# Kernel tuning notes

Hardware: AMD Instinct MI355X
Metric: run time of the kernel (lower is better)

## Reference

```python
"""Hybrid bidirectional encoder layer (parallel head groups, Hymba-style).

Per layer (sandwich RMSNorm around every sub-layer, Conformer macaron FFNs):
  x = x + 0.5 * post1(SwiGLU_1(pre1(x)))
  h = pre_mix(x); z = h @ w_in           (one combined input projection)
     z -> [pool channels | q | k | v]
     mixer A: multi-scale centred pooling (windows 2,4,8,16), minus token,
              per-group linear map, per-channel scale      -> (B,S,POOL_DIM)
     mixer B: dilated sliding-window attention, 3 head groups with
              (window, dilation) = (128,1),(512,4),(2048,16), ALiBi bias,
              group outputs weighted by their softmax denominators
                                                            -> (B,S,ATTN_DIM)
  x = x + post_mix(concat(A, B) @ w_out)
  x = x + 0.5 * post2(SwiGLU_2(pre2(x)))
Input x: (BATCH, SEQ, D_MODEL) float32; output: (BATCH, SEQ, D_MODEL).
All per-layer weights carry a leading DEPTH axis.
"""
import math
import jax, jax.numpy as jnp
from jax import lax
import numpy as np

D_MODEL = 1024
BATCH = 8
SEQ = 8192
DEPTH = 1

HEAD_DIM = 64
POOL_WINDOWS = (2, 4, 8, 16)
POOL_GROUP_DIM = D_MODEL // 16
POOL_DIM = len(POOL_WINDOWS) * POOL_GROUP_DIM
ATTN_GROUPS = ((128, 1), (512, 4), (2048, 16))
N_ATTN_HEADS = (D_MODEL - POOL_DIM) // HEAD_DIM
HEADS_PER_GROUP = N_ATTN_HEADS // len(ATTN_GROUPS)
ATTN_DIM = N_ATTN_HEADS * HEAD_DIM
D_MIX = POOL_DIM + ATTN_DIM
D_IN = POOL_DIM + 3 * ATTN_DIM
D_FF = 64 * int(math.ceil(8 * D_MODEL / (3 * 64)))
RMS_EPS = 1e-6


def alibi_slopes():
    s = np.array([2.0 ** (-8.0 * (i + 1) / N_ATTN_HEADS) for i in range(N_ATTN_HEADS)], np.float32)
    return jnp.asarray(s)


def rmsnorm(x, g):
    xf = x.astype(jnp.float32)
    y = xf * lax.rsqrt(jnp.mean(xf * xf, axis=-1, keepdims=True) + RMS_EPS)
    return (y * g.astype(jnp.float32)).astype(x.dtype)


def swiglu(h, w_gate, w_up, w_down):
    return (jax.nn.silu(h @ w_gate) * (h @ w_up)) @ w_down


def pool_mixer(u, w_lin, scale):
    """u: (B,S,POOL_DIM). Centred mean over [t - w/2, t + w/2) (boundary-clipped,
    divided by actual count) minus the token, per-group linear, per-channel scale."""
    B, S, _ = u.shape
    G = len(POOL_WINDOWS)
    uf = u.astype(jnp.float32).reshape(B, S, G, POOL_GROUP_DIM)
    csum = jnp.concatenate([jnp.zeros((B, 1, G, POOL_GROUP_DIM), jnp.float32),
                            jnp.cumsum(uf, axis=1)], axis=1)
    t = jnp.arange(S)
    outs = []
    for g, w in enumerate(POOL_WINDOWS):
        lo = jnp.clip(t - w // 2, 0, S)
        hi = jnp.clip(t - w // 2 + w, 0, S)
        cg = csum[:, :, g]
        win_sum = jnp.take(cg, hi, axis=1) - jnp.take(cg, lo, axis=1)
        mean = win_sum / (hi - lo).astype(jnp.float32)[None, :, None]
        outs.append(mean - uf[:, :, g])
    y = jnp.stack(outs, axis=2).astype(u.dtype)
    y = jnp.einsum('bsgc,gce->bsge', y, w_lin)
    return y.reshape(B, S, POOL_DIM) * scale


def dilated_window_attention(q, k, v, window, dilation, slopes):
    """q,k,v: (B,S,H,Dh). Each query t attends to t + j*dilation for
    |j| <= (window/2)/dilation (both sides, plus itself), keys gathered by stride
    via the residue-class reshape; banded blocks of size n_side. ALiBi bias
    -m_h * |t - s|. Returns normalised output (B,S,H,Dh) and log-denominator (B,S,H)."""
    B, S, H, Dh = q.shape
    n_side = (window // 2) // dilation
    blk = n_side
    L = S // dilation
    nb = -(-L // blk)
    Lp = nb * blk

    def to_sub(a):
        return a.reshape(B, L, dilation, H, Dh).transpose(0, 2, 1, 3, 4).reshape(B * dilation, L, H, Dh)

    def windows(a):
        a = jnp.pad(to_sub(a), ((0, 0), (blk, Lp - L + blk), (0, 0), (0, 0)))
        a = a.reshape(-1, nb + 2, blk, H, Dh)
        return jnp.concatenate([a[:, :-2], a[:, 1:-1], a[:, 2:]], axis=2)

    qs = jnp.pad(to_sub(q), ((0, 0), (0, Lp - L), (0, 0), (0, 0))).reshape(-1, nb, blk, H, Dh)
    kw, vw = windows(k), windows(v)

    rel = jnp.arange(3 * blk)[None, :] - blk - jnp.arange(blk)[:, None]
    key_idx = (jnp.arange(nb)[:, None] - 1) * blk + jnp.arange(3 * blk)[None, :]
    valid = (jnp.abs(rel) <= n_side)[None] & ((key_idx >= 0) & (key_idx < L))[:, None, :]
    dist = (jnp.abs(rel) * dilation).astype(jnp.float32)
    bias = -slopes.astype(jnp.float32)[:, None, None] * dist[None]

    s = jnp.einsum('znqhd,znkhd->znhqk', qs, kw).astype(jnp.float32) * (Dh ** -0.5)
    s = jnp.where(valid[None, :, None], s + bias[None, None], -jnp.inf)
    m = jnp.max(s, axis=-1, keepdims=True)
    p = jnp.exp(s - m)
    den = jnp.sum(p, axis=-1)
    o = jnp.einsum('znhqk,znkhd->znqhd', p, vw.astype(jnp.float32))
    den_t = jnp.swapaxes(den, 2, 3)
    o = o / den_t[..., None]
    lse = jnp.swapaxes(m[..., 0], 2, 3) + jnp.log(den_t)

    def from_sub(a):
        a = a.reshape((B, dilation, Lp) + a.shape[3:])[:, :, :L]
        a = jnp.swapaxes(a, 1, 2)
        return a.reshape((B, S) + a.shape[3:])

    return from_sub(o), from_sub(lse)


def attention_mixer(q, k, v):
    """q,k,v: (B,S,N_ATTN_HEADS,HEAD_DIM) -> (B,S,ATTN_DIM)."""
    B, S = q.shape[:2]
    slopes = alibi_slopes()
    outs, lses = [], []
    for gi, (window, dilation) in enumerate(ATTN_GROUPS):
        hs = slice(gi * HEADS_PER_GROUP, (gi + 1) * HEADS_PER_GROUP)
        o, lse = dilated_window_attention(q[:, :, hs], k[:, :, hs], v[:, :, hs],
                                          window, dilation, slopes[hs])
        outs.append(o)
        lses.append(lse)
    alpha = jax.nn.softmax(jnp.stack(lses, axis=0), axis=0)
    o = jnp.concatenate([outs[g] * alpha[g][..., None] for g in range(len(ATTN_GROUPS))], axis=2)
    return o.reshape(B, S, ATTN_DIM).astype(q.dtype)


def setup_inputs(seed: int = 0) -> dict:
    key = jax.random.key(seed)
    ks = jax.random.split(key, 20)
    f32 = jnp.float32

    def nrm(k, shape, fan_in):
        return jax.random.normal(k, shape, f32) * (fan_in ** -0.5)

    def gain(k, n):
        return 1.0 + 0.02 * jax.random.normal(k, (DEPTH, n), f32)

    return {
        "x": jax.random.normal(ks[0], (BATCH, SEQ, D_MODEL), f32),
        "g_ffn1_pre": gain(ks[1], D_MODEL),
        "w1_gate": nrm(ks[2], (DEPTH, D_MODEL, D_FF), D_MODEL),
        "w1_up": nrm(ks[3], (DEPTH, D_MODEL, D_FF), D_MODEL),
        "w1_down": nrm(ks[4], (DEPTH, D_FF, D_MODEL), D_FF),
        "g_ffn1_post": gain(ks[5], D_MODEL),
        "g_mix_pre": gain(ks[6], D_MODEL),
        "w_in": nrm(ks[7], (DEPTH, D_MODEL, D_IN), D_MODEL),
        "w_pool_lin": nrm(ks[8], (DEPTH, len(POOL_WINDOWS), POOL_GROUP_DIM, POOL_GROUP_DIM), POOL_GROUP_DIM),
        "pool_scale": gain(ks[9], POOL_DIM),
        "w_out": nrm(ks[10], (DEPTH, D_MIX, D_MODEL), D_MIX),
        "g_mix_post": gain(ks[11], D_MODEL),
        "g_ffn2_pre": gain(ks[12], D_MODEL),
        "w2_gate": nrm(ks[13], (DEPTH, D_MODEL, D_FF), D_MODEL),
        "w2_up": nrm(ks[14], (DEPTH, D_MODEL, D_FF), D_MODEL),
        "w2_down": nrm(ks[15], (DEPTH, D_FF, D_MODEL), D_FF),
        "g_ffn2_post": gain(ks[16], D_MODEL),
    }


def reference(x, g_ffn1_pre, w1_gate, w1_up, w1_down, g_ffn1_post, g_mix_pre, w_in,
              w_pool_lin, pool_scale, w_out, g_mix_post, g_ffn2_pre, w2_gate, w2_up,
              w2_down, g_ffn2_post):
    B, S, _ = x.shape
    for l in range(DEPTH):
        x = x + 0.5 * rmsnorm(swiglu(rmsnorm(x, g_ffn1_pre[l]), w1_gate[l], w1_up[l], w1_down[l]),
                              g_ffn1_post[l])
        h = rmsnorm(x, g_mix_pre[l])
        z = h @ w_in[l]
        u = z[..., :POOL_DIM]
        qkv = z[..., POOL_DIM:].reshape(B, S, 3, N_ATTN_HEADS, HEAD_DIM)
        a_pool = pool_mixer(u, w_pool_lin[l], pool_scale[l])
        a_attn = attention_mixer(qkv[:, :, 0], qkv[:, :, 1], qkv[:, :, 2])
        mix = jnp.concatenate([a_pool.astype(x.dtype), a_attn.astype(x.dtype)], axis=-1) @ w_out[l]
        x = x + rmsnorm(mix, g_mix_post[l])
        x = x + 0.5 * rmsnorm(swiglu(rmsnorm(x, g_ffn2_pre[l]), w2_gate[l], w2_up[l], w2_down[l]),
                              g_ffn2_post[l])
    return x
```

## Files before the change

kernel.hip:

```cpp
#include <hip/hip_runtime.h>
#include <hip/hip_cooperative_groups.h>
#include <cstdio>
#include <cstdint>
namespace cg = cooperative_groups;

#define LAS __attribute__((address_space(3)))
typedef unsigned short bf16_t;
typedef short bf16x8 __attribute__((ext_vector_type(8)));
typedef short s16x4 __attribute__((ext_vector_type(4)));
typedef float f32x4 __attribute__((ext_vector_type(4)));
typedef float f32x2 __attribute__((ext_vector_type(2)));
typedef unsigned u32x4 __attribute__((ext_vector_type(4)));
typedef unsigned u32x2 __attribute__((ext_vector_type(2)));
typedef __bf16 bf16v2 __attribute__((ext_vector_type(2)));

constexpr int BATCH = 8, SEQ = 8192, DM = 1024, MROWS = BATCH * SEQ;
constexpr int DFF = 2752, DFFP = 2816;
constexpr int NGU = 2 * DFFP;
constexpr int DIN = 2560, NHEAD = 12;
constexpr int QOFF = 256, KOFF_Z = 1024, VOFF_Z = 1792;
constexpr float RMS_EPS = 1e-6f;

constexpr size_t MiB = 1u << 20;
constexpr size_t WS_WGU1 = 0, WS_WD1 = 12 * MiB, WS_WIN = 18 * MiB, WS_WOUT = 24 * MiB, WS_WGU2 = 26 * MiB, WS_WD2 = 38 * MiB, WS_WLT = 44 * MiB;
constexpr size_t WS_LSE = 45 * MiB;
constexpr size_t WS_H = 64 * MiB;
constexpr size_t WS_Y = 192 * MiB;
constexpr size_t WS_A = 320 * MiB;
constexpr size_t WS_END = 672 * MiB;
static_assert((size_t)NGU * DM * 2 <= 12 * MiB && (size_t)DM * DFFP * 2 <= 6 * MiB && (size_t)DIN * DM * 2 <= 6 * MiB, "weight map");

__device__ __forceinline__ unsigned pk_bf16(float lo, float hi) { f32x2 v = {lo, hi}; bf16v2 c = __builtin_convertvector(v, bf16v2); return __builtin_bit_cast(unsigned, c); }
__device__ __forceinline__ float bf_lo(unsigned u) { return __uint_as_float(u << 16); }
__device__ __forceinline__ float bf_hi(unsigned u) { return __uint_as_float(u & 0xffff0000u); }
__device__ __forceinline__ float wave_sum(float v) {
#pragma unroll
    for (int o = 1; o < 64; o <<= 1) v += __shfl_xor(v, o);
    return v;
}

namespace pg8 {
constexpr int BM = 256, BK = 64, HALF = 128, HTB = HALF * BK * 2, STAGE_BYTES = 8 * HTB, NXCD = 8, WGM = 8;
__host__ __device__ __forceinline__ int lds_byte(int r, int c) { const int st = (r >> 4) * 2 + (c >> 5), rr = r & 15, cc = c & 31, ob = rr * 64 + cc * 2; return st * 1024 + (ob ^ (((ob >> 9) & 1) << 5)); }
__host__ __device__ __forceinline__ void stage_rc(int b, int& R, int& C) { const int st = b / 1024, sb = b % 1024, swz = sb ^ (((sb >> 9) & 1) << 5); R = (st >> 1) * 16 + swz / 64; C = (st & 1) * 32 + (swz % 64) / 2; }
__host__ __device__ __forceinline__ int perm32(int rho) { const int n = rho >> 4, i = rho & 15; return 8 * (i >> 2) + 4 * n + (i & 3); }

struct Unit { int pm, pn; };
struct Gemm { const bf16_t* A; const bf16_t* Bt; int M, N, K; };

struct StaticOrder {
    int nM, nN, nwg, G, c;
    __host__ __device__ void init(int M, int N, int G_, int c_) { nM = M / BM; nN = N / BM; nwg = nM * nN; G = G_; c = c_; }
    __host__ __device__ bool next(int i, Unit& u) const {
        const long L = (long)i * G + c; if (L >= nwg) return false;
        int wgid = (int)L; { const int q = nwg / NXCD, r = nwg % NXCD, xcd = wgid % NXCD, off = wgid / NXCD; wgid = (xcd < r ? xcd * (q + 1) : r * (q + 1) + (xcd - r) * q) + off; }
        const int nig = WGM * nN, gid = wgid / nig, fm = gid * WGM, gsz = (nM - fm) < WGM ? (nM - fm) : WGM;
        u.pm = fm + ((wgid % nig) % gsz); u.pn = (wgid % nig) / gsz; return true;
    }
    __device__ __forceinline__ void a_ready(const Unit&) const {}
    __device__ __forceinline__ void done(const Unit&) const {}
};

struct EpiBf16 {
    static constexpr bool PERM = true, AFTER_DRAIN = false;
    bf16_t* O; int ldc;
    __device__ __forceinline__ void operator()(const f32x4 (&acc)[2][2][4][2], const Unit& u, int wr, int wc, int fr, int fq) const {
        const int row0 = u.pm * BM + wr * 64 + fr; const int col0 = u.pn * BM + wc * 32 + 8 * fq;
#pragma unroll
        for (int ai = 0; ai < 2; ++ai)
#pragma unroll
            for (int m = 0; m < 4; ++m) { bf16_t* rowp = O + (size_t)(row0 + ai * HALF + m * 16) * ldc + col0;
#pragma unroll
                for (int bj = 0; bj < 2; ++bj) { const f32x4 v0 = acc[ai][bj][m][0], v1 = acc[ai][bj][m][1];
                    u32x4 w; w.x = pk_bf16(v0[0], v0[1]); w.y = pk_bf16(v0[2], v0[3]); w.z = pk_bf16(v1[0], v1[1]); w.w = pk_bf16(v1[2], v1[3]);
                    *(u32x4*)(rowp + bj * HALF) = w; } }
    }
};
__device__ __forceinline__ float silu_mul(float g, float u) { const float e = __builtin_amdgcn_exp2f(g * -1.44269504089f); return g * __builtin_amdgcn_rcpf(1.0f + e) * u; }
struct EpiSwiGLU {
    static constexpr bool PERM = true, AFTER_DRAIN = false;
    bf16_t* O; int ldc;
    __device__ __forceinline__ void operator()(const f32x4 (&acc)[2][2][4][2], const Unit& u, int wr, int wc, int fr, int fq) const {
        const int row0 = u.pm * BM + wr * 64 + fr; const int col0 = u.pn * HALF + wc * 32 + 8 * fq;
#pragma unroll
        for (int ai = 0; ai < 2; ++ai)
#pragma unroll
            for (int m = 0; m < 4; ++m) { bf16_t* rowp = O + (size_t)(row0 + ai * HALF + m * 16) * ldc + col0;
                const f32x4 g0 = acc[ai][0][m][0], g1 = acc[ai][0][m][1], u0 = acc[ai][1][m][0], u1 = acc[ai][1][m][1];
                u32x4 w; w.x = pk_bf16(silu_mul(g0[0], u0[0]), silu_mul(g0[1], u0[1])); w.y = pk_bf16(silu_mul(g0[2], u0[2]), silu_mul(g0[3], u0[3]));
                w.z = pk_bf16(silu_mul(g1[0], u1[0]), silu_mul(g1[1], u1[1])); w.w = pk_bf16(silu_mul(g1[2], u1[2]), silu_mul(g1[3], u1[3]));
                *(u32x4*)rowp = w; }
    }
};

template <class Epi, class Sched, bool ALIGN_EPI = false, bool SP2 = false>
__device__ __forceinline__ void gemm_phase(LAS unsigned char* lds, const Gemm g, const Sched& S, const Epi& E) {
    const int tid = threadIdx.x, wid = __builtin_amdgcn_readfirstlane(tid >> 6), lane = tid & 63, wr = wid >> 2, wc = wid & 3, fr = lane & 15, fq = lane >> 4;
    const int K = g.K, nt = K / BK;
    unsigned voffA[2], voffB[2];
#pragma unroll
    for (int i = 0; i < 2; ++i) { int R, C; stage_rc(tid * 16 + i * 8192, R, C); const int Rb = Epi::PERM ? ((R & ~31) + perm32(R & 31)) : R;
        voffA[i] = (unsigned)(R * K + C) * 2u; voffB[i] = (unsigned)(Rb * K + C) * 2u; }
    const size_t kstep = (size_t)(BK * 2);
    const size_t hstep = (size_t)HALF * K * 2;
    const size_t tstep = 2 * hstep;
    const unsigned ldsw = (unsigned)wid * 1024u;
    const int aoff = lds_byte(wr * 64 + fr, fq * 8), boff = lds_byte(wc * 32 + fr, fq * 8);
#define PG8_SA(b, h) (((b) * 2 + (h)) * HTB)
#define PG8_SB(b, h) ((4 + (b) * 2 + (h)) * HTB)
#define PG8_STAGE(bufoff, gbase, voff) do { _Pragma("unroll") for (int _i = 0; _i < 2; ++_i) \
        __builtin_amdgcn_global_load_lds((const unsigned*)((const char*)(gbase) + (voff)[_i]), (LAS unsigned*)(lds + (bufoff) + ldsw + _i * 8192), 16, 0, 0); } while (0)
#define PG8_LDA(dst, b, h) do { _Pragma("unroll") for (int m = 0; m < 4; ++m) _Pragma("unroll") for (int k = 0; k < 2; ++k) dst[m][k] = *(const LAS bf16x8*)(lds + PG8_SA(b, h) + aoff + m * 2048 + k * 1024); } while (0)
#define PG8_LDB(dst, b, h) do { _Pragma("unroll") for (int n = 0; n < 2; ++n) _Pragma("unroll") for (int k = 0; k < 2; ++k) dst[n][k] = *(const LAS bf16x8*)(lds + PG8_SB(b, h) + boff + n * 2048 + k * 1024); } while (0)
#define PG8_MMA(ai, bj, At, Bt) do { __builtin_amdgcn_s_setprio(1); _Pragma("unroll") for (int m = 0; m < 4; ++m) _Pragma("unroll") for (int n = 0; n < 2; ++n) _Pragma("unroll") for (int k = 0; k < 2; ++k) \
        acc[ai][bj][m][n] = __builtin_amdgcn_mfma_f32_16x16x32_bf16(Bt[n][k], At[m][k], acc[ai][bj][m][n], 0, 0, 0); __builtin_amdgcn_s_setprio(0); } while (0)
#define PG8_WAIT_V(n) asm volatile("s_waitcnt vmcnt(" #n ")" ::: "memory")
#define PG8_WAIT_L(n) asm volatile("s_waitcnt lgkmcnt(" #n ")" ::: "memory")
#define PG8_BAR __builtin_amdgcn_s_barrier()
#define PG8_SCHED __builtin_amdgcn_sched_barrier(0)
    Unit cur, nxt; int ui = 0;
    if (!S.next(0, cur)) return;
    f32x4 acc[2][2][4][2];
#pragma unroll
    for (int a = 0; a < 2; ++a)
#pragma unroll
        for (int b = 0; b < 2; ++b)
#pragma unroll
            for (int m = 0; m < 4; ++m)
#pragma unroll
                for (int n = 0; n < 2; ++n) acc[a][b][m][n] = (f32x4){0.f, 0.f, 0.f, 0.f};
    bf16x8 At[4][2], B0[2][2], B1[2][2];
    const char* cA = (const char*)g.A + (size_t)cur.pm * tstep; const char* cB = (const char*)g.Bt + (size_t)cur.pn * tstep;
    S.a_ready(cur);
    if constexpr (SP2) {
        PG8_STAGE(PG8_SB(0, 0), cB, voffB); PG8_STAGE(PG8_SB(0, 1), cB + hstep, voffB); PG8_STAGE(PG8_SA(0, 0), cA, voffA); PG8_STAGE(PG8_SA(0, 1), cA + hstep, voffA);
        if (wr == 1) PG8_BAR;
        PG8_WAIT_V(2); PG8_BAR;
        PG8_STAGE(PG8_SB(1, 0), cB + kstep, voffB); PG8_STAGE(PG8_SA(1, 0), cA + kstep, voffA); PG8_STAGE(PG8_SB(1, 1), cB + hstep + kstep, voffB);
        PG8_WAIT_V(6); PG8_BAR;
    } else {
        PG8_STAGE(PG8_SB(0, 0), cB, voffB); PG8_STAGE(PG8_SA(0, 0), cA, voffA); PG8_STAGE(PG8_SB(0, 1), cB + hstep, voffB); PG8_STAGE(PG8_SA(0, 1), cA + hstep, voffA);
        if (wr == 1) PG8_BAR;
        PG8_WAIT_V(4); PG8_BAR;
        PG8_STAGE(PG8_SB(1, 0), cB + kstep, voffB); PG8_STAGE(PG8_SA(1, 0), cA + kstep, voffA); PG8_STAGE(PG8_SB(1, 1), cB + hstep + kstep, voffB);
        PG8_WAIT_V(6); PG8_BAR;
    }
    for (;;) {
        const bool has_next = S.next(ui + 1, nxt);
        const char* nA = has_next ? (const char*)g.A + (size_t)nxt.pm * tstep : cA; const char* nB = has_next ? (const char*)g.Bt + (size_t)nxt.pn * tstep : cB;
        for (int t = 0; t < nt; t += 2) {
            const bool last = (t == nt - 2);
            const char* a1 = cA + (size_t)(t + 1) * kstep;
            const char* a2 = last ? nA : cA + (size_t)(t + 2) * kstep; const char* b2 = last ? nB : cB + (size_t)(t + 2) * kstep;
            const char* a3 = a2 + kstep; const char* b3 = b2 + kstep;
            if (last && has_next) S.a_ready(nxt);
            if constexpr (SP2) {
            PG8_LDB(B0, 0, 0); PG8_LDB(B1, 0, 1); PG8_SCHED; PG8_LDA(At, 0, 0); PG8_STAGE(PG8_SA(1, 1), a1 + hstep, voffA);
            PG8_WAIT_V(8); PG8_WAIT_L(0); PG8_BAR; PG8_MMA(0, 0, At, B0); PG8_MMA(0, 1, At, B1); PG8_BAR; PG8_SCHED;
            PG8_LDA(At, 0, 1); PG8_STAGE(PG8_SB(0, 0), b2, voffB); PG8_STAGE(PG8_SB(0, 1), b2 + hstep, voffB); PG8_STAGE(PG8_SA(0, 0), a2, voffA);
            PG8_WAIT_V(8); PG8_WAIT_L(0); PG8_BAR; PG8_MMA(1, 0, At, B0); PG8_MMA(1, 1, At, B1); PG8_BAR; PG8_SCHED;
            PG8_LDB(B0, 1, 0); PG8_LDB(B1, 1, 1); PG8_SCHED; PG8_LDA(At, 1, 0); PG8_STAGE(PG8_SA(0, 1), a2 + hstep, voffA);
            PG8_WAIT_V(8); PG8_WAIT_L(0); PG8_BAR; PG8_MMA(0, 0, At, B0); PG8_MMA(0, 1, At, B1); PG8_BAR; PG8_SCHED;
            PG8_LDA(At, 1, 1); PG8_STAGE(PG8_SB(1, 0), b3, voffB); PG8_STAGE(PG8_SB(1, 1), b3 + hstep, voffB); PG8_STAGE(PG8_SA(1, 0), a3, voffA);
            PG8_WAIT_V(8); PG8_WAIT_L(0); PG8_BAR; PG8_MMA(1, 0, At, B0); PG8_MMA(1, 1, At, B1); PG8_BAR; PG8_SCHED;
            } else {
            PG8_LDB(B0, 0, 0); PG8_SCHED; PG8_LDA(At, 0, 0); PG8_STAGE(PG8_SA(1, 1), a1 + hstep, voffA);
            PG8_WAIT_L(8); PG8_BAR; PG8_WAIT_L(0); PG8_MMA(0, 0, At, B0); PG8_BAR; PG8_SCHED;
            PG8_LDB(B1, 0, 1); PG8_STAGE(PG8_SB(0, 0), b2, voffB);
            PG8_BAR; PG8_WAIT_L(0); PG8_MMA(0, 1, At, B1); PG8_BAR;
            PG8_LDA(At, 0, 1); PG8_STAGE(PG8_SA(0, 0), a2, voffA);
            PG8_BAR; PG8_WAIT_L(0); PG8_MMA(1, 0, At, B0); PG8_BAR; PG8_SCHED;
            PG8_STAGE(PG8_SB(0, 1), b2 + hstep, voffB);
            PG8_WAIT_V(6); PG8_BAR; PG8_MMA(1, 1, At, B1); PG8_BAR;
            PG8_LDB(B0, 1, 0); PG8_SCHED; PG8_LDA(At, 1, 0); PG8_STAGE(PG8_SA(0, 1), a2 + hstep, voffA);
            PG8_WAIT_L(8); PG8_BAR; PG8_WAIT_L(0); PG8_MMA(0, 0, At, B0); PG8_BAR; PG8_SCHED;
            PG8_LDB(B1, 1, 1); PG8_STAGE(PG8_SB(1, 0), b3, voffB);
            PG8_BAR; PG8_WAIT_L(0); PG8_MMA(0, 1, At, B1); PG8_BAR;
            PG8_LDA(At, 1, 1); PG8_STAGE(PG8_SA(1, 0), a3, voffA);
            PG8_BAR; PG8_WAIT_L(0); PG8_MMA(1, 0, At, B0); PG8_BAR; PG8_SCHED;
            PG8_STAGE(PG8_SB(1, 1), b3 + hstep, voffB);
            PG8_WAIT_V(6); PG8_BAR; PG8_MMA(1, 1, At, B1); PG8_BAR;
            }
        }
        if constexpr (ALIGN_EPI) { if (wr == 0) PG8_BAR; }
        if constexpr (!Epi::AFTER_DRAIN) { E(acc, cur, wr, wc, fr, fq); S.done(cur); }
        if (!has_next) break;
#pragma unroll
        for (int a = 0; a < 2; ++a)
#pragma unroll
            for (int b = 0; b < 2; ++b)
#pragma unroll
                for (int m = 0; m < 4; ++m)
#pragma unroll
                    for (int n = 0; n < 2; ++n) acc[a][b][m][n] = (f32x4){0.f, 0.f, 0.f, 0.f};
        cur = nxt; cA = nA; cB = nB; ++ui;
        if constexpr (ALIGN_EPI) { if (wr == 1) PG8_BAR; }
    }
    PG8_WAIT_V(0);
    if constexpr (!ALIGN_EPI) { if (wr == 0) PG8_BAR; }
    PG8_BAR;
#undef PG8_SA
#undef PG8_SB
#undef PG8_STAGE
#undef PG8_LDA
#undef PG8_LDB
#undef PG8_MMA
#undef PG8_WAIT_V
#undef PG8_WAIT_L
#undef PG8_BAR
#undef PG8_SCHED
}
}

constexpr int NWAVES = 8, NTHREADS = NWAVES * 64;
constexpr int RING_BYTES = 131072, LDS_BYTES = 147456;

__device__ __forceinline__ void transpose_item(const float* W, int N, bf16_t* WT, int ldt, int k0, int n0, int drow0, LAS float* scr, int lane) {
#pragma unroll 8
    for (int i = 0; i < 32; ++i) { const int kk = 2 * i + (lane >> 5); scr[kk * 33 + (lane & 31)] = W[(size_t)(k0 + kk) * N + n0 + (lane & 31)]; }
    asm volatile("s_waitcnt lgkmcnt(0)" ::: "memory");
    const int c = lane & 7;
#pragma unroll
    for (int j = 0; j < 4; ++j) { const int n = (lane >> 3) + 8 * j; const LAS float* s = scr + (8 * c) * 33 + n;
        u32x4 o; o.x = pk_bf16(s[0 * 33], s[1 * 33]); o.y = pk_bf16(s[2 * 33], s[3 * 33]); o.z = pk_bf16(s[4 * 33], s[5 * 33]); o.w = pk_bf16(s[6 * 33], s[7 * 33]);
        *(u32x4*)(WT + (size_t)(drow0 + n) * ldt + k0 + 8 * c) = o; }
    asm volatile("s_waitcnt lgkmcnt(0)" ::: "memory");
}

struct Args { const float* in[17]; float* out; unsigned char* ws; int ph_lo, ph_hi; };

__device__ __forceinline__ void p0_weights(const Args& a, LAS unsigned char* lds, int gw, int NGW, int wave, int lane, int gtid, int NGT) {
    LAS float* scr = (LAS float*)(lds + wave * 16384);
    unsigned char* ws = a.ws;
    constexpr int I_G = (DM / 64) * (DFF / 32);
    constexpr int I_D = (DFF / 64) * (DM / 32);
    constexpr int I_IN = (DM / 64) * (DIN / 32);
    constexpr int I_OUT = (DM / 64) * (DM / 32);
    constexpr int NITEMS = 2 * (2 * I_G + I_D) + I_IN + I_OUT;
    for (int it = gw; it < NITEMS; it += NGW) {
        int r = it;
        bool done = false;
#pragma unroll
        for (int f = 0; f < 2; ++f) {
            if (done) break;
            const float* Wg = a.in[f ? 13 : 2]; const float* Wu = a.in[f ? 14 : 3]; const float* Wd = a.in[f ? 15 : 4];
            bf16_t* WGU = (bf16_t*)(ws + (f ? WS_WGU2 : WS_WGU1)); bf16_t* WD = (bf16_t*)(ws + (f ? WS_WD2 : WS_WD1));
            if (r < 2 * I_G) { const int up = r >= I_G; const int q = up ? r - I_G : r; const int nblk = DFF / 32, kb = q / nblk, nb = q % nblk, n0 = nb * 32;
                transpose_item(up ? Wu : Wg, DFF, WGU, DM, kb * 64, n0, 256 * (n0 >> 7) + (n0 & 127) + (up ? 128 : 0), scr, lane); done = true; break; }
            r -= 2 * I_G;
            if (r < I_D) { const int nblk = DM / 32, kb = r / nblk, nb = r % nblk; transpose_item(Wd, DM, WD, DFFP, kb * 64, nb * 32, nb * 32, scr, lane); done = true; break; }
            r -= I_D;
        }
        if (done) continue;
        if (r < I_IN) { const int nblk = DIN / 32, kb = r / nblk, nb = r % nblk; transpose_item(a.in[7], DIN, (bf16_t*)(ws + WS_WIN), DM, kb * 64, nb * 32, nb * 32, scr, lane); continue; }
        r -= I_IN;
        { const int nblk = DM / 32, kb = r / nblk, nb = r % nblk; transpose_item(a.in[10], DM, (bf16_t*)(ws + WS_WOUT), DM, kb * 64, nb * 32, nb * 32, scr, lane); }
    }
    for (int f = 0; f < 2; ++f) {
        u32x4* WGU = (u32x4*)(ws + (f ? WS_WGU2 : WS_WGU1)); u32x4* WD = (u32x4*)(ws + (f ? WS_WD2 : WS_WD1));
        for (int i = gtid; i < 128 * 128; i += NGT) { const int pr = i >> 7, c = i & 127; const int row = 256 * 21 + (pr < 64 ? 64 + pr : 128 + pr); WGU[(size_t)row * (DM / 8) + c] = (u32x4){0u, 0u, 0u, 0u}; }
        for (int i = gtid; i < 1024 * 8; i += NGT) { const int row = i >> 3, c = i & 7; WD[(size_t)row * (DFFP / 8) + (DFF / 8) + c] = (u32x4){0u, 0u, 0u, 0u}; }
    }
    { bf16_t* wlt = (bf16_t*)(ws + WS_WLT); const float* wl = a.in[8];
      for (int i = gtid; i < 4 * 64 * 64; i += NGT) { const int g = i >> 12, e = (i >> 6) & 63, c = i & 63; wlt[i] = (bf16_t)(pk_bf16(wl[g * 4096 + c * 64 + e], 0.f) & 0xffffu); } }
}

template <bool HAS_Y, bool WRITE_X, bool WRITE_H>
__device__ __forceinline__ void norm_pass(const float* xin, const bf16_t* y, const float* gpost, float coef, float* xout, const float* gnext, bf16_t* hout, int gw, int NGW, int lane) {
    f32x4 gp[4], gn[4];
#pragma unroll
    for (int j = 0; j < 4; ++j) { gp[j] = HAS_Y ? *(const f32x4*)(gpost + 4 * lane + 256 * j) : (f32x4){0.f, 0.f, 0.f, 0.f}; gn[j] = WRITE_H ? *(const f32x4*)(gnext + 4 * lane + 256 * j) : (f32x4){0.f, 0.f, 0.f, 0.f}; }
    for (int row = gw; row < MROWS; row += NGW) {
        const f32x4* xr = (const f32x4*)(xin + (size_t)row * DM) + lane;
        f32x4 v[4];
#pragma unroll
        for (int j = 0; j < 4; ++j) v[j] = xr[64 * j];
        if constexpr (HAS_Y) {
            const u32x2* yr = (const u32x2*)(y + (size_t)row * DM) + lane;
            f32x4 yv[4]; float ss = 0.f;
#pragma unroll
            for (int j = 0; j < 4; ++j) { const u32x2 u = yr[64 * j]; yv[j] = (f32x4){bf_lo(u.x), bf_hi(u.x), bf_lo(u.y), bf_hi(u.y)}; ss += (yv[j].x * yv[j].x + yv[j].y * yv[j].y) + (yv[j].z * yv[j].z + yv[j].w * yv[j].w); }
            const float r = coef * __builtin_amdgcn_rsqf(wave_sum(ss) * (1.0f / DM) + RMS_EPS);
#pragma unroll
            for (int j = 0; j < 4; ++j) v[j] = v[j] + yv[j] * gp[j] * r;
        }
        if constexpr (WRITE_X) {
            f32x4* xo = (f32x4*)(xout + (size_t)row * DM) + lane;
#pragma unroll
            for (int j = 0; j < 4; ++j) xo[64 * j] = v[j];
        }
        if constexpr (WRITE_H) {
            float ss = 0.f;
#pragma unroll
            for (int j = 0; j < 4; ++j) ss += (v[j].x * v[j].x + v[j].y * v[j].y) + (v[j].z * v[j].z + v[j].w * v[j].w);
            const float r = __builtin_amdgcn_rsqf(wave_sum(ss) * (1.0f / DM) + RMS_EPS);
            u32x2* ho = (u32x2*)(hout + (size_t)row * DM) + lane;
#pragma unroll
            for (int j = 0; j < 4; ++j) { const f32x4 h = v[j] * gn[j] * r; ho[64 * j] = (u32x2){pk_bf16(h.x, h.y), pk_bf16(h.z, h.w)}; }
        }
    }
}

__device__ __forceinline__ void pool_phase(const bf16_t* z, const bf16_t* wlt, const float* pscale, bf16_t* mix, int gw, int NGW, int lane) {
    const int fr = lane & 15, fq = lane >> 4;
    for (int task = gw; task < (MROWS / 16) * 4; task += NGW) {
        const int strip = task >> 2, gi = task & 3, row = strip * 16 + fr, t = row & (SEQ - 1), bbase = row - t;
        const int hw = 1 << gi;
        const int lo = max(t - hw, 0), hi = min(t + hw, SEQ);
        const float inv = 1.0f / (float)(hi - lo);
        bf16x8 yb[2];
#pragma unroll
        for (int kk = 0; kk < 2; ++kk) {
            const int c0 = gi * 64 + 8 * fq + 32 * kk;
            float s[8];
#pragma unroll
            for (int e = 0; e < 8; ++e) s[e] = 0.f;
            for (int tt = lo; tt < hi; ++tt) { const u32x4 u = *(const u32x4*)(z + (size_t)(bbase + tt) * DIN + c0);
                s[0] += bf_lo(u.x); s[1] += bf_hi(u.x); s[2] += bf_lo(u.y); s[3] += bf_hi(u.y); s[4] += bf_lo(u.z); s[5] += bf_hi(u.z); s[6] += bf_lo(u.w); s[7] += bf_hi(u.w); }
            const u32x4 u = *(const u32x4*)(z + (size_t)row * DIN + c0);
            u32x4 p; p.x = pk_bf16(s[0] * inv - bf_lo(u.x), s[1] * inv - bf_hi(u.x)); p.y = pk_bf16(s[2] * inv - bf_lo(u.y), s[3] * inv - bf_hi(u.y));
            p.z = pk_bf16(s[4] * inv - bf_lo(u.z), s[5] * inv - bf_hi(u.z)); p.w = pk_bf16(s[6] * inv - bf_lo(u.w), s[7] * inv - bf_hi(u.w));
            yb[kk] = __builtin_bit_cast(bf16x8, p);
        }
#pragma unroll
        for (int eb = 0; eb < 4; ++eb) {
            f32x4 acc = {0.f, 0.f, 0.f, 0.f};
#pragma unroll
            for (int kk = 0; kk < 2; ++kk) { const bf16x8 wa = *(const bf16x8*)(wlt + (size_t)gi * 4096 + (16 * eb + fr) * 64 + 8 * fq + 32 * kk);
                acc = __builtin_amdgcn_mfma_f32_16x16x32_bf16(wa, yb[kk], acc, 0, 0, 0); }
            const f32x4 sc = *(const f32x4*)(pscale + gi * 64 + 16 * eb + 4 * fq);
            acc = acc * sc;
            *(u32x2*)(mix + (size_t)row * DM + gi * 64 + 16 * eb + 4 * fq) = (u32x2){pk_bf16(acc.x, acc.y), pk_bf16(acc.z, acc.w)};
        }
    }
}

constexpr int AT_PITCH = 144, AT_ROWS = 272, AT_KOFF = 0, AT_VOFF = AT_ROWS * AT_PITCH;
__device__ __forceinline__ void attn_phase(LAS unsigned char* lds, const bf16_t* z, bf16_t* mix, float* lse, int G, int bid, int tid) {
    const int lane = tid & 63, w = __builtin_amdgcn_readfirstlane(tid >> 6), fr = lane & 15, fq = lane >> 4;
    for (int i = tid; i < 16 * AT_PITCH / 4; i += NTHREADS) { ((LAS unsigned*)(lds + AT_VOFF + 256 * AT_PITCH))[i] = 0u; ((LAS unsigned*)(lds + AT_KOFF + 256 * AT_PITCH))[i] = 0u; }
    for (int unit = bid; unit < BATCH * NHEAD * 64; unit += G) {
        const int bh = unit >> 6, j = unit & 63, b = bh / NHEAD, h = bh - b * NHEAD, g = h >> 2;
        const int dsh = 2 * g, L = SEQ >> dsh;
        const int r = j >> (6 - dsh), c = j & ((64 >> dsh) - 1), n0 = c * 128;
        const size_t rowbase = (size_t)b * SEQ + r;
        __syncthreads();
        {
            u32x4 kv[4], vv[4];
#pragma unroll
            for (int i = 0; i < 4; ++i) { const int id = tid + NTHREADS * i, row = id >> 3, ch = id & 7, n = n0 - 64 + row;
                kv[i] = (u32x4){0u, 0u, 0u, 0u}; vv[i] = kv[i];
                if (n >= 0 && n < L) { const bf16_t* src = z + (rowbase + ((size_t)n << dsh)) * DIN + h * 64 + ch * 8; kv[i] = *(const u32x4*)(src + KOFF_Z); vv[i] = *(const u32x4*)(src + VOFF_Z); } }
#pragma unroll
            for (int i = 0; i < 4; ++i) { const int id = tid + NTHREADS * i, row = id >> 3, ch = id & 7;
                *(LAS u32x4*)(lds + AT_KOFF + row * AT_PITCH + ch * 16) = kv[i]; *(LAS u32x4*)(lds + AT_VOFF + row * AT_PITCH + ch * 16) = vv[i]; }
        }
        const int nq = n0 + 16 * w + fr;
        const size_t qrow = rowbase + ((size_t)nq << dsh);
        bf16x8 qf[2];
#pragma unroll
        for (int kk = 0; kk < 2; ++kk) qf[kk] = *(const bf16x8*)(z + qrow * DIN + QOFF + h * 64 + 8 * fq + 32 * kk);
        __syncthreads();
        f32x4 s[9];
#pragma unroll
        for (int kt = 0; kt < 9; ++kt) {
            const LAS unsigned char* kp = lds + AT_KOFF + (16 * w + 16 * kt + fr) * AT_PITCH + 16 * fq;
            const bf16x8 a0 = *(const LAS bf16x8*)kp, a1 = *(const LAS bf16x8*)(kp + 64);
            f32x4 acc = {0.f, 0.f, 0.f, 0.f};
            acc = __builtin_amdgcn_mfma_f32_16x16x32_bf16(a0, qf[0], acc, 0, 0, 0);
            acc = __builtin_amdgcn_mfma_f32_16x16x32_bf16(a1, qf[1], acc, 0, 0, 0);
            s[kt] = acc;
        }
        const float c1 = 0.125f * 1.44269504089f;
        const float c2 = exp2f(-8.0f * (float)(h + 1) / 12.0f) * (float)(1 << dsh) * 1.44269504089f;
        float mx = -INFINITY;
#pragma unroll
        for (int kt = 0; kt < 9; ++kt)
#pragma unroll
            for (int e = 0; e < 4; ++e) {
                const int rel = 16 * kt + 4 * fq + e - 64 - fr;
                const int nk = n0 + 16 * w + fr + rel;
                const bool ok = (rel >= -64) && (rel <= 64) && (nk >= 0) && (nk < L);
                const float v = ok ? s[kt][e] * c1 - c2 * (float)(rel < 0 ? -rel : rel) : -INFINITY;
                s[kt][e] = v; mx = fmaxf(mx, v);
            }
        mx = fmaxf(mx, __shfl_xor(mx, 16)); mx = fmaxf(mx, __shfl_xor(mx, 32));
        float sum = 0.f;
#pragma unroll
        for (int kt = 0; kt < 9; ++kt)
#pragma unroll
            for (int e = 0; e < 4; ++e) { const float p = __builtin_amdgcn_exp2f(s[kt][e] - mx); s[kt][e] = p; sum += p; }
        sum += __shfl_xor(sum, 16); sum += __shfl_xor(sum, 32);
        f32x4 o[4];
#pragma unroll
        for (int db = 0; db < 4; ++db) o[db] = (f32x4){0.f, 0.f, 0.f, 0.f};
        const int tq = (lane & 15) >> 2, tp = lane & 3;
#pragma unroll
        for (int cc = 0; cc < 5; ++cc) {
            u32x4 pp; pp.x = pk_bf16(s[2 * cc][0], s[2 * cc][1]); pp.y = pk_bf16(s[2 * cc][2], s[2 * cc][3]);
            if (cc < 4) { pp.z = pk_bf16(s[2 * cc + 1][0], s[2 * cc + 1][1]); pp.w = pk_bf16(s[2 * cc + 1][2], s[2 * cc + 1][3]); } else { pp.z = 0u; pp.w = 0u; }
            const bf16x8 pb = __builtin_bit_cast(bf16x8, pp);
            const LAS unsigned char* vp = lds + AT_VOFF + (16 * w + 32 * cc + 4 * fq + tq) * AT_PITCH + 8 * tp;
#pragma unroll
            for (int db = 0; db < 4; ++db) {
                const s16x4 v0 = __builtin_amdgcn_ds_read_tr16_b64_v4i16((LAS s16x4*)(vp + 32 * db));
                const s16x4 v1 = __builtin_amdgcn_ds_read_tr16_b64_v4i16((LAS s16x4*)(vp + 16 * AT_PITCH + 32 * db));
                const bf16x8 va = {v0[0], v0[1], v0[2], v0[3], v1[0], v1[1], v1[2], v1[3]};
                o[db] = __builtin_amdgcn_mfma_f32_16x16x32_bf16(va, pb, o[db], 0, 0, 0);
            }
        }
        const float inv = 1.0f / sum;
        bf16_t* op = mix + qrow * DM + 256 + h * 64 + 4 * fq;
#pragma unroll
        for (int db = 0; db < 4; ++db) { const f32x4 v = o[db] * inv; *(u32x2*)(op + 16 * db) = (u32x2){pk_bf16(v.x, v.y), pk_bf16(v.z, v.w)}; }
        if (fq == 0) lse[qrow * NHEAD + h] = (mx + __builtin_amdgcn_logf(sum)) * 0.69314718056f;
    }
    __syncthreads();
}

__device__ __forceinline__ void alpha_pass(bf16_t* mix, const float* lse, int gw, int NGW, int lane) {
    const int hg = lane >> 4;
    for (int row = gw; row < MROWS; row += NGW) {
        const float* lr = lse + (size_t)row * NHEAD;
        const float l0 = lr[hg], l1 = lr[4 + hg], l2 = lr[8 + hg];
        const float m = fmaxf(l0, fmaxf(l1, l2));
        const float e0 = __expf(l0 - m), e1 = __expf(l1 - m), e2 = __expf(l2 - m);
        const float inv = 1.0f / (e0 + e1 + e2);
        const float al[3] = {e0 * inv, e1 * inv, e2 * inv};
        u32x2* p = (u32x2*)(mix + (size_t)row * DM + 256) + lane;
#pragma unroll
        for (int i = 0; i < 3; ++i) { const u32x2 u = p[64 * i]; const float a = al[i];
            p[64 * i] = (u32x2){pk_bf16(bf_lo(u.x) * a, bf_hi(u.x) * a), pk_bf16(bf_lo(u.y) * a, bf_hi(u.y) * a)}; }
    }
}

__global__ void __launch_bounds__(NTHREADS, 2) fwd_kernel(Args args) {
    extern __shared__ __attribute__((aligned(16))) unsigned char lds_raw[];
    LAS unsigned char* lds = (LAS unsigned char*)lds_raw;
    cg::grid_group grid = cg::this_grid();
    const int tid = threadIdx.x, lane = tid & 63, wave = __builtin_amdgcn_readfirstlane(tid >> 6);
    const int G = gridDim.x, bid = blockIdx.x;
    const int gw = bid * NWAVES + wave, NGW = G * NWAVES, gtid = bid * NTHREADS + tid, NGT = G * NTHREADS;
    unsigned char* ws = args.ws;
    bf16_t* WGU1 = (bf16_t*)(ws + WS_WGU1); bf16_t* WD1 = (bf16_t*)(ws + WS_WD1); bf16_t* WIN = (bf16_t*)(ws + WS_WIN); bf16_t* WOUT = (bf16_t*)(ws + WS_WOUT);
    bf16_t* WGU2 = (bf16_t*)(ws + WS_WGU2); bf16_t* WD2 = (bf16_t*)(ws + WS_WD2); bf16_t* WLT = (bf16_t*)(ws + WS_WLT);
// ... 73 lines not shown
```

Baseline: 3.261 ms.

## Stage GEMM epilogue via LDS, prefetch next rows/units, unroll pool windows

GEMM epilogues now write bf16 tiles into a per-wave LDS staging area and read them back so each lane stores contiguous row segments, giving more coalesced global stores. The residual/RMSNorm row loop prefetches the next row's x and y while processing the current one. The attention phase loads K/V/Q for the next work unit during the current unit's compute, and the pool mixer is templated per window with fully unrolled clamped loads. Together these trade extra LDS, more registers and some redundant clamped loads for hiding global memory latency.

New measurement: 3.172 ms. 2.7% less time.

```diff
diff --git a/kernel.hip b/kernel.hip
--- a/kernel.hip
+++ b/kernel.hip
@@ -61,35 +61,49 @@
     __device__ __forceinline__ void done(const Unit&) const {}
 };
 
+constexpr int EPI_PITCH = 144, EPI_WAVE_BYTES = 16 * EPI_PITCH;
 struct EpiBf16 {
     static constexpr bool PERM = true, AFTER_DRAIN = false;
     bf16_t* O; int ldc;
-    __device__ __forceinline__ void operator()(const f32x4 (&acc)[2][2][4][2], const Unit& u, int wr, int wc, int fr, int fq) const {
-        const int row0 = u.pm * BM + wr * 64 + fr; const int col0 = u.pn * BM + wc * 32 + 8 * fq;
+    __device__ __forceinline__ void operator()(const f32x4 (&acc)[2][2][4][2], const Unit& u, int wr, int wc, int fr, int fq, LAS unsigned char* stg) const {
+        const int lane = fr + 16 * fq, r4 = lane >> 2, c4 = lane & 3;
+        bf16_t* base = O + (size_t)(u.pm * BM + wr * 64 + r4) * ldc + u.pn * BM + wc * 32 + c4 * 8;
+        LAS unsigned char* wp = stg + fr * EPI_PITCH + fq * 16; const LAS unsigned char* rp = stg + r4 * EPI_PITCH + c4 * 16;
 #pragma unroll
         for (int ai = 0; ai < 2; ++ai)
 #pragma unroll
-            for (int m = 0; m < 4; ++m) { bf16_t* rowp = O + (size_t)(row0 + ai * HALF + m * 16) * ldc + col0;
+            for (int m = 0; m < 4; ++m) {
 #pragma unroll
                 for (int bj = 0; bj < 2; ++bj) { const f32x4 v0 = acc[ai][bj][m][0], v1 = acc[ai][bj][m][1];
                     u32x4 w; w.x = pk_bf16(v0[0], v0[1]); w.y = pk_bf16(v0[2], v0[3]); w.z = pk_bf16(v1[0], v1[1]); w.w = pk_bf16(v1[2], v1[3]);
-                    *(u32x4*)(rowp + bj * HALF) = w; } }
+                    *(LAS u32x4*)(wp + bj * 64) = w; }
+                bf16_t* rowp = base + (size_t)(ai * HALF + m * 16) * ldc;
+#pragma unroll
+                for (int bj = 0; bj < 2; ++bj) { const u32x4 v = *(const LAS u32x4*)(rp + bj * 64); *(u32x4*)(rowp + bj * HALF) = v; }
+            }
     }
 };
 __device__ __forceinline__ float silu_mul(float g, float u) { const float e = __builtin_amdgcn_exp2f(g * -1.44269504089f); return g * __builtin_amdgcn_rcpf(1.0f + e) * u; }
 struct EpiSwiGLU {
     static constexpr bool PERM = true, AFTER_DRAIN = false;
     bf16_t* O; int ldc;
-    __device__ __forceinline__ void operator()(const f32x4 (&acc)[2][2][4][2], const Unit& u, int wr, int wc, int fr, int fq) const {
-        const int row0 = u.pm * BM + wr * 64 + fr; const int col0 = u.pn * HALF + wc * 32 + 8 * fq;
+    __device__ __forceinline__ void operator()(const f32x4 (&acc)[2][2][4][2], const Unit& u, int wr, int wc, int fr, int fq, LAS unsigned char* stg) const {
+        const int lane = fr + 16 * fq, r4 = lane >> 2, c4 = lane & 3;
+        bf16_t* base = O + (size_t)(u.pm * BM + wr * 64 + r4) * ldc + u.pn * HALF + wc * 32 + c4 * 8;
+        LAS unsigned char* wp = stg + fr * EPI_PITCH + fq * 16; const LAS unsigned char* rp = stg + r4 * EPI_PITCH + c4 * 16;
 #pragma unroll
         for (int ai = 0; ai < 2; ++ai)
 #pragma unroll
-            for (int m = 0; m < 4; ++m) { bf16_t* rowp = O + (size_t)(row0 + ai * HALF + m * 16) * ldc + col0;
-                const f32x4 g0 = acc[ai][0][m][0], g1 = acc[ai][0][m][1], u0 = acc[ai][1][m][0], u1 = acc[ai][1][m][1];
-                u32x4 w; w.x = pk_bf16(silu_mul(g0[0], u0[0]), silu_mul(g0[1], u0[1])); w.y = pk_bf16(silu_mul(g0[2], u0[2]), silu_mul(g0[3], u0[3]));
-                w.z = pk_bf16(silu_mul(g1[0], u1[0]), silu_mul(g1[1], u1[1])); w.w = pk_bf16(silu_mul(g1[2], u1[2]), silu_mul(g1[3], u1[3]));
-                *(u32x4*)rowp = w; }
+            for (int mp = 0; mp < 2; ++mp) {
+#pragma unroll
+                for (int mm = 0; mm < 2; ++mm) { const int m = 2 * mp + mm;
+                    const f32x4 g0 = acc[ai][0][m][0], g1 = acc[ai][0][m][1], u0 = acc[ai][1][m][0], u1 = acc[ai][1][m][1];
+                    u32x4 w; w.x = pk_bf16(silu_mul(g0[0], u0[0]), silu_mul(g0[1], u0[1])); w.y = pk_bf16(silu_mul(g0[2], u0[2]), silu_mul(g0[3], u0[3]));
+                    w.z = pk_bf16(silu_mul(g1[0], u1[0]), silu_mul(g1[1], u1[1])); w.w = pk_bf16(silu_mul(g1[2], u1[2]), silu_mul(g1[3], u1[3]));
+                    *(LAS u32x4*)(wp + mm * 64) = w; }
+#pragma unroll
+                for (int mm = 0; mm < 2; ++mm) { const u32x4 v = *(const LAS u32x4*)(rp + mm * 64); *(u32x4*)(base + (size_t)(ai * HALF + (2 * mp + mm) * 16) * ldc) = v; }
+            }
     }
 };
 
@@ -183,7 +197,7 @@
             }
         }
         if constexpr (ALIGN_EPI) { if (wr == 0) PG8_BAR; }
-        if constexpr (!Epi::AFTER_DRAIN) { E(acc, cur, wr, wc, fr, fq); S.done(cur); }
+        if constexpr (!Epi::AFTER_DRAIN) { E(acc, cur, wr, wc, fr, fq, lds + STAGE_BYTES + wid * EPI_WAVE_BYTES); S.done(cur); }
         if (!has_next) break;
 #pragma unroll
         for (int a = 0; a < 2; ++a)
@@ -213,7 +227,7 @@
 }
 
 constexpr int NWAVES = 8, NTHREADS = NWAVES * 64;
-constexpr int RING_BYTES = 131072, LDS_BYTES = 147456;
+constexpr int RING_BYTES = 131072, LDS_BYTES = RING_BYTES + 8 * pg8::EPI_WAVE_BYTES;
 
 __device__ __forceinline__ void transpose_item(const float* W, int N, bf16_t* WT, int ldt, int k0, int n0, int drow0, LAS float* scr, int lane) {
 #pragma unroll 8
@@ -270,16 +284,32 @@
     f32x4 gp[4], gn[4];
 #pragma unroll
     for (int j = 0; j < 4; ++j) { gp[j] = HAS_Y ? *(const f32x4*)(gpost + 4 * lane + 256 * j) : (f32x4){0.f, 0.f, 0.f, 0.f}; gn[j] = WRITE_H ? *(const f32x4*)(gnext + 4 * lane + 256 * j) : (f32x4){0.f, 0.f, 0.f, 0.f}; }
+    f32x4 nv[4]; u32x2 nyr[4];
+    if (gw < MROWS) {
+        const f32x4* xr = (const f32x4*)(xin + (size_t)gw * DM) + lane;
+#pragma unroll
+        for (int j = 0; j < 4; ++j) nv[j] = xr[64 * j];
+        if constexpr (HAS_Y) { const u32x2* yr = (const u32x2*)(y + (size_t)gw * DM) + lane;
+#pragma unroll
+            for (int j = 0; j < 4; ++j) nyr[j] = yr[64 * j]; }
+    }
     for (int row = gw; row < MROWS; row += NGW) {
-        const f32x4* xr = (const f32x4*)(xin + (size_t)row * DM) + lane;
-        f32x4 v[4];
-#pragma unroll
-        for (int j = 0; j < 4; ++j) v[j] = xr[64 * j];
+        f32x4 v[4]; u32x2 yraw[4];
+#pragma unroll
+        for (int j = 0; j < 4; ++j) { v[j] = nv[j]; if constexpr (HAS_Y) yraw[j] = nyr[j]; }
+        const int nrow = row + NGW;
+        if (nrow < MROWS) {
+            const f32x4* xr = (const f32x4*)(xin + (size_t)nrow * DM) + lane;
+#pragma unroll
+            for (int j = 0; j < 4; ++j) nv[j] = xr[64 * j];
+            if constexpr (HAS_Y) { const u32x2* yr = (const u32x2*)(y + (size_t)nrow * DM) + lane;
+#pragma unroll
+                for (int j = 0; j < 4; ++j) nyr[j] = yr[64 * j]; }
+        }
         if constexpr (HAS_Y) {
-            const u32x2* yr = (const u32x2*)(y + (size_t)row * DM) + lane;
             f32x4 yv[4]; float ss = 0.f;
 #pragma unroll
-            for (int j = 0; j < 4; ++j) { const u32x2 u = yr[64 * j]; yv[j] = (f32x4){bf_lo(u.x), bf_hi(u.x), bf_lo(u.y), bf_hi(u.y)}; ss += (yv[j].x * yv[j].x + yv[j].y * yv[j].y) + (yv[j].z * yv[j].z + yv[j].w * yv[j].w); }
+            for (int j = 0; j < 4; ++j) { const u32x2 u = yraw[j]; yv[j] = (f32x4){bf_lo(u.x), bf_hi(u.x), bf_lo(u.y), bf_hi(u.y)}; ss += (yv[j].x * yv[j].x + yv[j].y * yv[j].y) + (yv[j].z * yv[j].z + yv[j].w * yv[j].w); }
             const float r = coef * __builtin_amdgcn_rsqf(wave_sum(ss) * (1.0f / DM) + RMS_EPS);
 #pragma unroll
             for (int j = 0; j < 4; ++j) v[j] = v[j] + yv[j] * gp[j] * r;
@@ -301,66 +331,82 @@
     }
 }
 
+template <int GI>
+__device__ __forceinline__ void pool_task(const bf16_t* z, const bf16_t* wlt, const float* pscale, bf16_t* mix, int strip, int lane) {
+    constexpr int HW = 1 << GI, WN = 2 * HW;
+    const int fr = lane & 15, fq = lane >> 4;
+    const int row = strip * 16 + fr, t = row & (SEQ - 1), bbase = row - t;
+    const int lo = max(t - HW, 0), hi = min(t + HW, SEQ);
+    const float inv = 1.0f / (float)(hi - lo);
+    bf16x8 yb[2];
+#pragma unroll
+    for (int kk = 0; kk < 2; ++kk) {
+        const int c0 = GI * 64 + 8 * fq + 32 * kk;
+        u32x4 ld[WN];
+#pragma unroll
+        for (int i = 0; i < WN; ++i) { const int tt = min(max(t - HW + i, 0), SEQ - 1); ld[i] = *(const u32x4*)(z + (size_t)(bbase + tt) * DIN + c0); }
+        float s[8];
+#pragma unroll
+        for (int e = 0; e < 8; ++e) s[e] = 0.f;
+#pragma unroll
+        for (int i = 0; i < WN; ++i) { const int tt = t - HW + i; const float mk = (tt >= 0 && tt < SEQ) ? 1.0f : 0.0f; const u32x4 u = ld[i];
+            s[0] += mk * bf_lo(u.x); s[1] += mk * bf_hi(u.x); s[2] += mk * bf_lo(u.y); s[3] += mk * bf_hi(u.y); s[4] += mk * bf_lo(u.z); s[5] += mk * bf_hi(u.z); s[6] += mk * bf_lo(u.w); s[7] += mk * bf_hi(u.w); }
+        const u32x4 u = ld[HW];
+        u32x4 p; p.x = pk_bf16(s[0] * inv - bf_lo(u.x), s[1] * inv - bf_hi(u.x)); p.y = pk_bf16(s[2] * inv - bf_lo(u.y), s[3] * inv - bf_hi(u.y));
+        p.z = pk_bf16(s[4] * inv - bf_lo(u.z), s[5] * inv - bf_hi(u.z)); p.w = pk_bf16(s[6] * inv - bf_lo(u.w), s[7] * inv - bf_hi(u.w));
+        yb[kk] = __builtin_bit_cast(bf16x8, p);
+    }
+#pragma unroll
+    for (int eb = 0; eb < 4; ++eb) {
+        f32x4 acc = {0.f, 0.f, 0.f, 0.f};
+#pragma unroll
+        for (int kk = 0; kk < 2; ++kk) { const bf16x8 wa = *(const bf16x8*)(wlt + (size_t)GI * 4096 + (16 * eb + fr) * 64 + 8 * fq + 32 * kk);
+            acc = __builtin_amdgcn_mfma_f32_16x16x32_bf16(wa, yb[kk], acc, 0, 0, 0); }
+        const f32x4 sc = *(const f32x4*)(pscale + GI * 64 + 16 * eb + 4 * fq);
+        acc = acc * sc;
+        *(u32x2*)(mix + (size_t)row * DM + GI * 64 + 16 * eb + 4 * fq) = (u32x2){pk_bf16(acc.x, acc.y), pk_bf16(acc.z, acc.w)};
+    }
+}
 __device__ __forceinline__ void pool_phase(const bf16_t* z, const bf16_t* wlt, const float* pscale, bf16_t* mix, int gw, int NGW, int lane) {
-    const int fr = lane & 15, fq = lane >> 4;
-    for (int task = gw; task < (MROWS / 16) * 4; task += NGW) {
-        const int strip = task >> 2, gi = task & 3, row = strip * 16 + fr, t = row & (SEQ - 1), bbase = row - t;
-        const int hw = 1 << gi;
-        const int lo = max(t - hw, 0), hi = min(t + hw, SEQ);
-        const float inv = 1.0f / (float)(hi - lo);
-        bf16x8 yb[2];
-#pragma unroll
-        for (int kk = 0; kk < 2; ++kk) {
-            const int c0 = gi * 64 + 8 * fq + 32 * kk;
-            float s[8];
-#pragma unroll
-            for (int e = 0; e < 8; ++e) s[e] = 0.f;
-            for (int tt = lo; tt < hi; ++tt) { const u32x4 u = *(const u32x4*)(z + (size_t)(bbase + tt) * DIN + c0);
-                s[0] += bf_lo(u.x); s[1] += bf_hi(u.x); s[2] += bf_lo(u.y); s[3] += bf_hi(u.y); s[4] += bf_lo(u.z); s[5] += bf_hi(u.z); s[6] += bf_lo(u.w); s[7] += bf_hi(u.w); }
-            const u32x4 u = *(const u32x4*)(z + (size_t)row * DIN + c0);
-            u32x4 p; p.x = pk_bf16(s[0] * inv - bf_lo(u.x), s[1] * inv - bf_hi(u.x)); p.y = pk_bf16(s[2] * inv - bf_lo(u.y), s[3] * inv - bf_hi(u.y));
-            p.z = pk_bf16(s[4] * inv - bf_lo(u.z), s[5] * inv - bf_hi(u.z)); p.w = pk_bf16(s[6] * inv - bf_lo(u.w), s[7] * inv - bf_hi(u.w));
-            yb[kk] = __builtin_bit_cast(bf16x8, p);
-        }
-#pragma unroll
-        for (int eb = 0; eb < 4; ++eb) {
-            f32x4 acc = {0.f, 0.f, 0.f, 0.f};
-#pragma unroll
-            for (int kk = 0; kk < 2; ++kk) { const bf16x8 wa = *(const bf16x8*)(wlt + (size_t)gi * 4096 + (16 * eb + fr) * 64 + 8 * fq + 32 * kk);
-                acc = __builtin_amdgcn_mfma_f32_16x16x32_bf16(wa, yb[kk], acc, 0, 0, 0); }
-            const f32x4 sc = *(const f32x4*)(pscale + gi * 64 + 16 * eb + 4 * fq);
-            acc = acc * sc;
-            *(u32x2*)(mix + (size_t)row * DM + gi * 64 + 16 * eb + 4 * fq) = (u32x2){pk_bf16(acc.x, acc.y), pk_bf16(acc.z, acc.w)};
-        }
+    for (int strip = gw; strip < MROWS / 16; strip += NGW) {
+        pool_task<0>(z, wlt, pscale, mix, strip, lane); pool_task<1>(z, wlt, pscale, mix, strip, lane);
+        pool_task<2>(z, wlt, pscale, mix, strip, lane); pool_task<3>(z, wlt, pscale, mix, strip, lane);
     }
 }
 
 constexpr int AT_PITCH = 144, AT_ROWS = 272, AT_KOFF = 0, AT_VOFF = AT_ROWS * AT_PITCH;
+struct AtUnit { int h, dsh, L, n0; size_t rowbase; };
+__device__ __forceinline__ AtUnit at_decode(int unit) {
+    AtUnit u; const int bh = unit >> 6, j = unit & 63, b = bh / NHEAD; u.h = bh - b * NHEAD; const int g = u.h >> 2;
+    u.dsh = 2 * g; u.L = SEQ >> u.dsh;
+    const int r = j >> (6 - u.dsh), c = j & ((64 >> u.dsh) - 1); u.n0 = c * 128; u.rowbase = (size_t)b * SEQ + r; return u;
+}
+__device__ __forceinline__ void at_fetch(const bf16_t* z, const AtUnit& u, int tid, int w, int fr, int fq, u32x4 (&kv)[4], u32x4 (&vv)[4], bf16x8 (&qf)[2]) {
+#pragma unroll
+    for (int i = 0; i < 4; ++i) { const int id = tid + NTHREADS * i, row = id >> 3, ch = id & 7, n = u.n0 - 64 + row;
+        kv[i] = (u32x4){0u, 0u, 0u, 0u}; vv[i] = kv[i];
+        if (n >= 0 && n < u.L) { const bf16_t* src = z + (u.rowbase + ((size_t)n << u.dsh)) * DIN + u.h * 64 + ch * 8; kv[i] = *(const u32x4*)(src + KOFF_Z); vv[i] = *(const u32x4*)(src + VOFF_Z); } }
+    const size_t qrow = u.rowbase + ((size_t)(u.n0 + 16 * w + fr) << u.dsh);
+#pragma unroll
+    for (int kk = 0; kk < 2; ++kk) qf[kk] = *(const bf16x8*)(z + qrow * DIN + QOFF + u.h * 64 + 8 * fq + 32 * kk);
+}
 __device__ __forceinline__ void attn_phase(LAS unsigned char* lds, const bf16_t* z, bf16_t* mix, float* lse, int G, int bid, int tid) {
     const int lane = tid & 63, w = __builtin_amdgcn_readfirstlane(tid >> 6), fr = lane & 15, fq = lane >> 4;
+    constexpr int NUNITS = BATCH * NHEAD * 64;
     for (int i = tid; i < 16 * AT_PITCH / 4; i += NTHREADS) { ((LAS unsigned*)(lds + AT_VOFF + 256 * AT_PITCH))[i] = 0u; ((LAS unsigned*)(lds + AT_KOFF + 256 * AT_PITCH))[i] = 0u; }
-    for (int unit = bid; unit < BATCH * NHEAD * 64; unit += G) {
-        const int bh = unit >> 6, j = unit & 63, b = bh / NHEAD, h = bh - b * NHEAD, g = h >> 2;
-        const int dsh = 2 * g, L = SEQ >> dsh;
-        const int r = j >> (6 - dsh), c = j & ((64 >> dsh) - 1), n0 = c * 128;
-        const size_t rowbase = (size_t)b * SEQ + r;
+    u32x4 kv[4], vv[4]; bf16x8 qn[2];
+    if (bid < NUNITS) { const AtUnit u0 = at_decode(bid); at_fetch(z, u0, tid, w, fr, fq, kv, vv, qn); }
+    for (int unit = bid; unit < NUNITS; unit += G) {
+        const AtUnit u = at_decode(unit);
+        const int h = u.h, dsh = u.dsh, L = u.L, n0 = u.n0;
         __syncthreads();
-        {
-            u32x4 kv[4], vv[4];
-#pragma unroll
-            for (int i = 0; i < 4; ++i) { const int id = tid + NTHREADS * i, row = id >> 3, ch = id & 7, n = n0 - 64 + row;
-                kv[i] = (u32x4){0u, 0u, 0u, 0u}; vv[i] = kv[i];
-                if (n >= 0 && n < L) { const bf16_t* src = z + (rowbase + ((size_t)n << dsh)) * DIN + h * 64 + ch * 8; kv[i] = *(const u32x4*)(src + KOFF_Z); vv[i] = *(const u32x4*)(src + VOFF_Z); } }
-#pragma unroll
-            for (int i = 0; i < 4; ++i) { const int id = tid + NTHREADS * i, row = id >> 3, ch = id & 7;
-                *(LAS u32x4*)(lds + AT_KOFF + row * AT_PITCH + ch * 16) = kv[i]; *(LAS u32x4*)(lds + AT_VOFF + row * AT_PITCH + ch * 16) = vv[i]; }
-        }
-        const int nq = n0 + 16 * w + fr;
-        const size_t qrow = rowbase + ((size_t)nq << dsh);
-        bf16x8 qf[2];
-#pragma unroll
-        for (int kk = 0; kk < 2; ++kk) qf[kk] = *(const bf16x8*)(z + qrow * DIN + QOFF + h * 64 + 8 * fq + 32 * kk);
+#pragma unroll
+        for (int i = 0; i < 4; ++i) { const int id = tid + NTHREADS * i, row = id >> 3, ch = id & 7;
+            *(LAS u32x4*)(lds + AT_KOFF + row * AT_PITCH + ch * 16) = kv[i]; *(LAS u32x4*)(lds + AT_VOFF + row * AT_PITCH + ch * 16) = vv[i]; }
+        bf16x8 qf[2]; qf[0] = qn[0]; qf[1] = qn[1];
+        const size_t qrow = u.rowbase + ((size_t)(n0 + 16 * w + fr) << dsh);
         __syncthreads();
+        if (unit + G < NUNITS) { const AtUnit un = at_decode(unit + G); at_fetch(z, un, tid, w, fr, fq, kv, vv, qn); }
         f32x4 s[9];
 #pragma unroll
         for (int kt = 0; kt < 9; ++kt) {
```
